# Performance work log

Measured on AMD Instinct MI355X. Metric: run time of the kernel, lower is better.

## Reference

```python
"""Hybrid bidirectional encoder trunk (2 layers), applied with the same weights to two request batches.

Inputs:  x_prompt (BATCH, SEQ, D_MODEL), x_sample (DEC_BATCH, DEC_SEQ, D_MODEL), plus weights.
Outputs: (y_prompt (BATCH, SEQ, D_MODEL), y_sample (DEC_BATCH, DEC_SEQ, D_MODEL)).

Each layer: h += 1/2 SwiGLU(RMSNorm(h)); h += Mixer(RMSNorm(h)); h += 1/2 SwiGLU(RMSNorm(h)).
Even layers: Mixer = [A: dilated sliding-window attention (mixture of dilations, ALiBi) ||
                      B: GQA with per-head RMS-normed q/k and 2-D axial rotary positions],
             one combined input projection, outputs concatenated into one output projection.
Odd layers:  Mixer = C: windowed (+-128) GQA with a learned per-head sink logit and ALiBi.
Final RMSNorm.
"""
import jax, jax.numpy as jnp
from jax import lax
import numpy as np

D_MODEL = 1024
BATCH = 1
SEQ = 16384
DEPTH = 2
DEC_BATCH = 4
DEC_SEQ = 4096

HEAD_DIM = 64
GRID_W = 64
BLOCK = 128
D_FF = 2816
EPS = 1e-6
NEG = -1e30
A_HEADS = 8
A_BRANCHES = ((128, 1), (512, 4), (2048, 16))
B_Q_HEADS = 8
B_KV_HEADS = 2
ROPE_THETA = 10000.0
C_Q_HEADS = 16
C_KV_HEADS = 4
C_WINDOW = 128

N_EVEN = (DEPTH + 1) // 2
N_ODD = DEPTH // 2
A_W = A_HEADS * HEAD_DIM
BQ_W = B_Q_HEADS * HEAD_DIM
BKV_W = B_KV_HEADS * HEAD_DIM
AB_COLS = 3 * A_W + BQ_W + 2 * BKV_W
AB_OUT = A_W + BQ_W
CQ_W = C_Q_HEADS * HEAD_DIM
CKV_W = C_KV_HEADS * HEAD_DIM
C_COLS = CQ_W + 2 * CKV_W


def alibi_slopes(n):
    return jnp.asarray(2.0 ** (-8.0 * (np.arange(n) + 1) / n), dtype=jnp.float32)


def rmsnorm(x, g):
    xf = x.astype(jnp.float32)
    y = xf * lax.rsqrt(jnp.mean(xf * xf, axis=-1, keepdims=True) + EPS)
    return (y * g.astype(jnp.float32)).astype(x.dtype)


def swiglu(x, w1, w3, w2):
    return (jax.nn.silu(x @ w1) * (x @ w3)) @ w2


def dilated_attention(q, k, v, slopes):
    """q,k,v: (B,T,H,Dh). Each branch gathers keys at offsets d*j, |d*j| <= window/2.
    Branch outputs are combined weighted by their softmax denominators."""
    bsz, T, H, Dh = q.shape
    nb = T // BLOCK
    scale = Dh ** -0.5
    offsets = [np.arange(-(w // (2 * d)), w // (2 * d) + 1) * d for (w, d) in A_BRANCHES]
    qb = q.reshape(bsz, nb, BLOCK, H, Dh).swapaxes(0, 1)
    starts = jnp.arange(nb) * BLOCK

    def one_block(args):
        qblk, start = args
        qf = qblk.astype(jnp.float32) * scale
        qpos = start + jnp.arange(BLOCK)
        ms, ls, os_ = [], [], []
        for off in offsets:
            off_j = jnp.asarray(off, dtype=jnp.int32)
            idx = qpos[:, None] + off_j[None, :]
            valid = (idx >= 0) & (idx < T)
            idxc = jnp.clip(idx, 0, T - 1)
            kg = jnp.take(k, idxc, axis=1).astype(jnp.float32)
            vg = jnp.take(v, idxc, axis=1).astype(jnp.float32)
            s = jnp.einsum('bqhd,bqkhd->bhqk', qf, kg)
            s = s - slopes[:, None, None] * jnp.abs(off_j.astype(jnp.float32))[None, None, :]
            s = jnp.where(valid[None, None], s, NEG)
            m = jnp.max(s, axis=-1, keepdims=True)
            p = jnp.exp(s - m)
            l = jnp.sum(p, axis=-1, keepdims=True)
            o = jnp.einsum('bhqk,bqkhd->bhqd', p, vg) / l
            ms.append(m); ls.append(l); os_.append(o)
        m_all = jnp.stack(ms)
        wgt = jnp.exp(m_all - jnp.max(m_all, axis=0, keepdims=True)) * jnp.stack(ls)
        out = jnp.sum(wgt * jnp.stack(os_), axis=0) / jnp.sum(wgt, axis=0)
        return out.transpose(0, 2, 1, 3)

    out = lax.map(one_block, (qb, starts))
    return out.swapaxes(0, 1).reshape(bsz, T, H, Dh)


def axial_rope(T):
    rows = T // GRID_W
    row = jnp.repeat(jnp.arange(rows), GRID_W).astype(jnp.float32)
    col = jnp.tile(jnp.arange(GRID_W), rows).astype(jnp.float32)
    half = HEAD_DIM // 2
    freqs = ROPE_THETA ** (-jnp.arange(0, half, 2, dtype=jnp.float32) / half)
    ang = jnp.concatenate([row[:, None] * freqs, col[:, None] * freqs], axis=-1)
    return jnp.cos(ang)[:, None, :], jnp.sin(ang)[:, None, :]


def apply_rope(x, cos, sin):
    xf = x.astype(jnp.float32)
    x1, x2 = xf[..., 0::2], xf[..., 1::2]
    r = jnp.stack([x1 * cos - x2 * sin, x1 * sin + x2 * cos], axis=-1)
    return r.reshape(xf.shape)


def global_gqa(q, k, v):
    """q: (B,T,Hq,Dh) f32, k,v: (B,T,Hkv,Dh). Dense bidirectional, 128-query blocks."""
    bsz, T, Hq, Dh = q.shape
    Hkv = k.shape[2]
    G = Hq // Hkv
    nb = T // BLOCK
    scale = Dh ** -0.5
    kf = k.astype(jnp.float32)
    vf = v.astype(jnp.float32)
    qb = (q * scale).reshape(bsz, nb, BLOCK, Hkv, G, Dh).swapaxes(0, 1)

    def one_block(qblk):
        s = jnp.einsum('bqhgd,bkhd->bhgqk', qblk, kf)
        p = jax.nn.softmax(s, axis=-1)
        return jnp.einsum('bhgqk,bkhd->bqhgd', p, vf)

    out = lax.map(one_block, qb)
    return out.swapaxes(0, 1).reshape(bsz, T, Hq, Dh)


def banded_sink_gqa(q, k, v, sinks, slopes):
    """q: (B,T,Hq,Dh), k,v: (B,T,Hkv,Dh); |t-s| <= C_WINDOW, ALiBi, per-head sink logit."""
    bsz, T, Hq, Dh = q.shape
    Hkv = k.shape[2]
    G = Hq // Hkv
    nb = T // BLOCK
    scale = Dh ** -0.5
    qb = q.astype(jnp.float32).reshape(bsz, nb, BLOCK, Hkv, G, Dh) * scale

    def band(x):
        xp = jnp.pad(x.astype(jnp.float32), ((0, 0), (BLOCK, BLOCK), (0, 0), (0, 0)))
        xp = xp.reshape(bsz, nb + 2, BLOCK, Hkv, Dh)
        return jnp.concatenate([xp[:, :-2], xp[:, 1:-1], xp[:, 2:]], axis=2)

    kw, vw = band(k), band(v)
    rel = (jnp.arange(3 * BLOCK) - BLOCK)[None, :] - jnp.arange(BLOCK)[:, None]
    kpos = (jnp.arange(nb) * BLOCK)[:, None] + jnp.arange(3 * BLOCK)[None, :] - BLOCK
    valid = (jnp.abs(rel)[None] <= C_WINDOW) & ((kpos >= 0) & (kpos < T))[:, None, :]
    s = jnp.einsum('bnqhgd,bnkhd->bnhgqk', qb, kw)
    s = s - slopes.reshape(Hkv, G)[:, :, None, None] * jnp.abs(rel).astype(jnp.float32)
    s = jnp.where(valid[None, :, None, None], s, NEG)
    sk = sinks.astype(jnp.float32).reshape(Hkv, G)[:, :, None, None]
    m = jnp.maximum(jnp.max(s, axis=-1, keepdims=True), sk)
    p = jnp.exp(s - m)
    denom = jnp.sum(p, axis=-1, keepdims=True) + jnp.exp(sk - m)
    o = jnp.einsum('bnhgqk,bnkhd->bnqhgd', p / denom, vw)
    return o.reshape(bsz, T, Hq, Dh)


def mixer_ab(u, w_in, w_out, q_gain, k_gain):
    bsz, T, _ = u.shape
    proj = u @ w_in
    splits = list(np.cumsum([A_W, A_W, A_W, BQ_W, BKV_W]))
    aq, ak, av, bq, bk, bv = jnp.split(proj, splits, axis=-1)
    shp = lambda t, h: t.reshape(bsz, T, h, HEAD_DIM)
    a_out = dilated_attention(shp(aq, A_HEADS), shp(ak, A_HEADS), shp(av, A_HEADS), alibi_slopes(A_HEADS))
    cos, sin = axial_rope(T)
    bqh = apply_rope(rmsnorm(shp(bq, B_Q_HEADS), q_gain), cos, sin)
    bkh = apply_rope(rmsnorm(shp(bk, B_KV_HEADS), k_gain), cos, sin)
    b_out = global_gqa(bqh, bkh, shp(bv, B_KV_HEADS))
    cat = jnp.concatenate([a_out.reshape(bsz, T, A_W), b_out.reshape(bsz, T, BQ_W)], axis=-1).astype(u.dtype)
    return cat @ w_out


def mixer_c(u, w_in, w_out, sinks):
    bsz, T, _ = u.shape
    proj = u @ w_in
    cq, ck, cv = jnp.split(proj, [CQ_W, CQ_W + CKV_W], axis=-1)
    o = banded_sink_gqa(cq.reshape(bsz, T, C_Q_HEADS, HEAD_DIM), ck.reshape(bsz, T, C_KV_HEADS, HEAD_DIM),
                        cv.reshape(bsz, T, C_KV_HEADS, HEAD_DIM), sinks, alibi_slopes(C_Q_HEADS))
    return o.reshape(bsz, T, CQ_W).astype(u.dtype) @ w_out


def trunk(x, norm_g, ffn_w1, ffn_w3, ffn_w2, ab_w_in, ab_w_out, ab_q_gain, ab_k_gain,
          c_w_in, c_w_out, c_sink, final_g):
    h = x
    for layer in range(DEPTH):
        h = h + 0.5 * swiglu(rmsnorm(h, norm_g[layer, 0]), ffn_w1[layer, 0], ffn_w3[layer, 0], ffn_w2[layer, 0])
        u = rmsnorm(h, norm_g[layer, 1])
        i = layer // 2
        if layer % 2 == 0:
            h = h + mixer_ab(u, ab_w_in[i], ab_w_out[i], ab_q_gain[i], ab_k_gain[i])
        else:
            h = h + mixer_c(u, c_w_in[i], c_w_out[i], c_sink[i])
        h = h + 0.5 * swiglu(rmsnorm(h, norm_g[layer, 2]), ffn_w1[layer, 1], ffn_w3[layer, 1], ffn_w2[layer, 1])
    return rmsnorm(h, final_g)


def setup_inputs(seed: int = 0) -> dict:
    key = jax.random.key(seed)
    ks = jax.random.split(key, 16)
    f32 = jnp.float32
    nrm = lambda k, shape, fan_in: jax.random.normal(k, shape, f32) * (fan_in ** -0.5)
    return {
        "x_prompt": jax.random.normal(ks[0], (BATCH, SEQ, D_MODEL), f32),
        "x_sample": jax.random.normal(ks[1], (DEC_BATCH, DEC_SEQ, D_MODEL), f32),
        "norm_g": 1.0 + 0.01 * jax.random.normal(ks[2], (DEPTH, 3, D_MODEL), f32),
        "ffn_w1": nrm(ks[3], (DEPTH, 2, D_MODEL, D_FF), D_MODEL),
        "ffn_w3": nrm(ks[4], (DEPTH, 2, D_MODEL, D_FF), D_MODEL),
        "ffn_w2": nrm(ks[5], (DEPTH, 2, D_FF, D_MODEL), D_FF),
        "ab_w_in": nrm(ks[6], (N_EVEN, D_MODEL, AB_COLS), D_MODEL),
        "ab_w_out": nrm(ks[7], (N_EVEN, AB_OUT, D_MODEL), AB_OUT),
        "ab_q_gain": 1.0 + 0.01 * jax.random.normal(ks[8], (N_EVEN, HEAD_DIM), f32),
        "ab_k_gain": 1.0 + 0.01 * jax.random.normal(ks[9], (N_EVEN, HEAD_DIM), f32),
        "c_w_in": nrm(ks[10], (N_ODD, D_MODEL, C_COLS), D_MODEL),
        "c_w_out": nrm(ks[11], (N_ODD, CQ_W, D_MODEL), CQ_W),
        "c_sink": jax.random.normal(ks[12], (N_ODD, C_Q_HEADS), f32),
        "final_g": 1.0 + 0.01 * jax.random.normal(ks[13], (D_MODEL,), f32),
    }


def reference(x_prompt, x_sample, norm_g, ffn_w1, ffn_w3, ffn_w2, ab_w_in, ab_w_out, ab_q_gain, ab_k_gain,
              c_w_in, c_w_out, c_sink, final_g):
    y_prompt = trunk(x_prompt, norm_g, ffn_w1, ffn_w3, ffn_w2, ab_w_in, ab_w_out, ab_q_gain, ab_k_gain,
                     c_w_in, c_w_out, c_sink, final_g)
    y_sample = trunk(x_sample, norm_g, ffn_w1, ffn_w3, ffn_w2, ab_w_in, ab_w_out, ab_q_gain, ab_k_gain,
                     c_w_in, c_w_out, c_sink, final_g)
    return (y_prompt, y_sample)
```

## Files before the change

### kernel.hip

```cpp
#include <hip/hip_runtime.h>
#include <hip/hip_cooperative_groups.h>
#include <cstdio>
namespace cg = cooperative_groups;

typedef unsigned short bf16_t;
typedef short bf16x8 __attribute__((ext_vector_type(8)));
typedef float f32x16 __attribute__((ext_vector_type(16)));
#define DI __device__ __forceinline__
#define OPAQUE_TID(v) int v = threadIdx.x; asm volatile("" : "+v"(v))
#define MFMA32(a, b, c) __builtin_amdgcn_mfma_f32_32x32x16_bf16((a), (b), (c), 0, 0, 0)

constexpr int NTOK = 32768, DM = 1024, DFF = 2816;
constexpr int PROMPT_T = 16384, SAMPLE_T = 4096;
constexpr float EPS = 1e-6f;
constexpr float LOG2E = 1.4426950408889634f;

constexpr size_t W_UPA = 0, W_DNA = 5767168, W_UPB = 8650752, W_DNB = 14417920, W_IN = 17301504, W_OUT = 19660800, W_TOTAL = 20709376;

struct Params {
  const float* x_prompt; const float* x_sample; const float* norm_g; const float* w1; const float* w3; const float* w2;
  const float* ab_w_in; const float* ab_w_out; const float* ab_qg; const float* ab_kg;
  const float* c_w_in; const float* c_w_out; const float* c_sink; const float* final_g;
  float* h; bf16_t* wts; bf16_t* xn; bf16_t* big; unsigned* bar;
  int ffn_chunks; int pad;
// ... 181 lines not shown
  const size_t tstep = 2 * hstep;
  const unsigned ldsw = (unsigned)wid * 1024u;
  const int aoff = lds_byte(wr * 64 + fr, fq * 8), boff = lds_byte(wc * 32 + fr, fq * 8);
#define PG8_SA(b, h) (((b) * 2 + (h)) * HTB)
#define PG8_SB(b, h) ((4 + (b) * 2 + (h)) * HTB)
#define PG8_STAGE(bufoff, gbase, voff) do { _Pragma("unroll") for (int _i = 0; _i < 2; ++_i) \
    __builtin_amdgcn_global_load_lds((const unsigned*)((const char*)(gbase) + (voff)[_i]), (PG8_LAS unsigned*)(lds + (bufoff) + ldsw + _i * 8192), 16, 0, 0); } while (0)
#define PG8_LDA(dst, b, h) do { _Pragma("unroll") for (int m = 0; m < 4; ++m) _Pragma("unroll") for (int k = 0; k < 2; ++k) dst[m][k] = *(const PG8_LAS bf16x8*)(lds + PG8_SA(b, h) + aoff + m * 2048 + k * 1024); } while (0)
#define PG8_LDB(dst, b, h) do { _Pragma("unroll") for (int n = 0; n < 2; ++n) _Pragma("unroll") for (int k = 0; k < 2; ++k) dst[n][k] = *(const PG8_LAS bf16x8*)(lds + PG8_SB(b, h) + boff + n * 2048 + k * 1024); } while (0)
#define PG8_MMA(ai, bj, At, Bt) do { __builtin_amdgcn_s_setprio(1); _Pragma("unroll") for (int m = 0; m < 4; ++m) _Pragma("unroll") for (int n = 0; n < 2; ++n) _Pragma("unroll") for (int k = 0; k < 2; ++k) \
    acc[ai][bj][m][n] = __builtin_amdgcn_mfma_f32_16x16x32_bf16(Bt[n][k], At[m][k], acc[ai][bj][m][n], 0, 0, 0); __builtin_amdgcn_s_setprio(0); } while (0)
#define PG8_WAIT_V(n) asm volatile("s_waitcnt vmcnt(" #n ")" ::: "memory")
#define PG8_WAIT_L(n) asm volatile("s_waitcnt lgkmcnt(" #n ")" ::: "memory")
#define PG8_BAR __builtin_amdgcn_s_barrier()
#define PG8_SCHED __builtin_amdgcn_sched_barrier(0)
  Unit cur, nxt; int ui = 0;
  if (!S.next(0, cur)) return;
  f32x4 acc[2][2][4][2];
  E.init(acc, cur, wr, wc, fr, fq);
  bf16x8 At[4][2], B0[2][2], B1[2][2];
  const char* cA = (const char*)gA + (size_t)cur.pm * tstep; const char* cB = (const char*)gBt + (size_t)cur.pn * tstep;
  PG8_STAGE(PG8_SB(0, 0), cB, voffB); PG8_STAGE(PG8_SA(0, 0), cA, voffA); PG8_STAGE(PG8_SB(0, 1), cB + hstep, voffB); PG8_STAGE(PG8_SA(0, 1), cA + hstep, voffA);
  if (wr == 1) PG8_BAR;
  PG8_WAIT_V(4); PG8_BAR;
  PG8_STAGE(PG8_SB(1, 0), cB + kstep, voffB); PG8_STAGE(PG8_SA(1, 0), cA + kstep, voffA); PG8_STAGE(PG8_SB(1, 1), cB + hstep + kstep, voffB);
  PG8_WAIT_V(6); PG8_BAR;
  for (;;) {
    const bool has_next = S.next(ui + 1, nxt);
    const char* nA = has_next ? (const char*)gA + (size_t)nxt.pm * tstep : cA; const char* nB = has_next ? (const char*)gBt + (size_t)nxt.pn * tstep : cB;
    for (int t = 0; t < nt; t += 2) {
      const bool last = (t == nt - 2);
      const char* a1 = cA + (size_t)(t + 1) * kstep;
      const char* a2 = last ? nA : cA + (size_t)(t + 2) * kstep; const char* b2 = last ? nB : cB + (size_t)(t + 2) * kstep;
      const char* a3 = a2 + kstep; const char* b3 = b2 + kstep;
      PG8_LDB(B0, 0, 0); PG8_SCHED; PG8_LDA(At, 0, 0); PG8_STAGE(PG8_SA(1, 1), a1 + hstep, voffA);
      PG8_WAIT_L(8); PG8_BAR; PG8_WAIT_L(0); PG8_MMA(0, 0, At, B0); PG8_BAR; PG8_SCHED;
      PG8_LDB(B1, 0, 1); PG8_STAGE(PG8_SB(0, 0), b2, voffB);
      PG8_BAR; PG8_WAIT_L(0); PG8_MMA(0, 1, At, B1); PG8_BAR;
      PG8_LDA(At, 0, 1); PG8_STAGE(PG8_SA(0, 0), a2, voffA);
      PG8_BAR; PG8_WAIT_L(0); PG8_MMA(1, 0, At, B0); PG8_BAR; PG8_SCHED;
      PG8_STAGE(PG8_SB(0, 1), b2 + hstep, voffB);
      PG8_WAIT_V(6); PG8_BAR; PG8_MMA(1, 1, At, B1); PG8_BAR;
      PG8_LDB(B0, 1, 0); PG8_SCHED; PG8_LDA(At, 1, 0); PG8_STAGE(PG8_SA(0, 1), a2 + hstep, voffA);
      PG8_WAIT_L(8); PG8_BAR; PG8_WAIT_L(0); PG8_MMA(0, 0, At, B0); PG8_BAR; PG8_SCHED;
      PG8_LDB(B1, 1, 1); PG8_STAGE(PG8_SB(1, 0), b3, voffB);
      PG8_BAR; PG8_WAIT_L(0); PG8_MMA(0, 1, At, B1); PG8_BAR;
      PG8_LDA(At, 1, 1); PG8_STAGE(PG8_SA(1, 0), a3, voffA);
      PG8_BAR; PG8_WAIT_L(0); PG8_MMA(1, 0, At, B0); PG8_BAR; PG8_SCHED;
      PG8_STAGE(PG8_SB(1, 1), b3 + hstep, voffB);
      PG8_WAIT_V(6); PG8_BAR; PG8_MMA(1, 1, At, B1); PG8_BAR;
    }
    E(acc, cur, wr, wc, fr, fq);
    if (!has_next) break;
    E.init(acc, nxt, wr, wc, fr, fq);
    cur = nxt; cA = nA; cB = nB; ++ui;
  }
  PG8_WAIT_V(0);
  if (wr == 0) PG8_BAR;
  PG8_BAR;
#undef PG8_SA
#undef PG8_SB
#undef PG8_STAGE
#undef PG8_LDA
#undef PG8_LDB
#undef PG8_MMA
#undef PG8_WAIT_V
#undef PG8_WAIT_L
#undef PG8_BAR
#undef PG8_SCHED
}

DI void bprep_phase(const Params& p) {
  OPAQUE_TID(tid);
  const int pi = tid & 31, tl = tid >> 5;
  const float fr = exp2f(-(float)((pi & 15) * 2) * (1.0f / 32.0f) * 13.287712379549449f);
  const float qg0 = p.ab_qg[2 * pi], qg1 = p.ab_qg[2 * pi + 1], kg0 = p.ab_kg[2 * pi], kg1 = p.ab_kg[2 * pi + 1];
  for (int t = blockIdx.x * 16 + tl; t < NTOK; t += gridDim.x * 16) {
    const int pos = (t < PROMPT_T) ? t : ((t - PROMPT_T) & (SAMPLE_T - 1));
    const float ang = (float)((pi < 16) ? (pos >> 6) : (pos & 63)) * fr;
    const float cs = __cosf(ang), sn = __sinf(ang);
    unsigned* rowp = (unsigned*)(p.big + (size_t)t * 2304);
#pragma unroll
    for (int hd = 0; hd < 10; ++hd) {
      const int col = (hd < 8) ? (1536 + hd * 64) : (2048 + (hd - 8) * 64);
      unsigned u = rowp[(col >> 1) + pi];
      float x1 = bflo(u), x2 = bfhi(u);
      float ss = x1 * x1 + x2 * x2;
#pragma unroll
      for (int o = 16; o > 0; o >>= 1) ss += __shfl_xor(ss, o);
      const float r = rsqrtf(ss * (1.0f / 64.0f) + EPS);
      x1 = x1 * r * ((hd < 8) ? qg0 : kg0); x2 = x2 * r * ((hd < 8) ? qg1 : kg1);
      rowp[(col >> 1) + pi] = pack2(x1 * cs - x2 * sn, x1 * sn + x2 * cs);
    }
  }
}

template <int MODE>
DI void naive_attn(const Params& p, const bf16_t* __restrict__ proj, int ld, int qoff, int koff, int voff, int nqh, int G, bf16_t* cat, int cat_off) {
  const int total = NTOK * nqh;
  for (int idx = blockIdx.x * 256 + threadIdx.x; idx < total; idx += gridDim.x * 256) {
    const int head = idx / NTOK, t = idx % NTOK, hk = head / G;
    const int seq_base = (t < PROMPT_T) ? 0 : (PROMPT_T + ((t - PROMPT_T) / SAMPLE_T) * SAMPLE_T);
    const int T = (t < PROMPT_T) ? PROMPT_T : SAMPLE_T;
    const int pos = t - seq_base;
    float q[64], o[64];
    { const uint4* qp = (const uint4*)(proj + (size_t)t * ld + qoff + head * 64);
#pragma unroll
      for (int c = 0; c < 8; ++c) { uint4 v = qp[c]; q[8*c] = bflo(v.x); q[8*c+1] = bfhi(v.x); q[8*c+2] = bflo(v.y); q[8*c+3] = bfhi(v.y); q[8*c+4] = bflo(v.z); q[8*c+5] = bfhi(v.z); q[8*c+6] = bflo(v.w); q[8*c+7] = bfhi(v.w); } }
#pragma unroll
    for (int d = 0; d < 64; ++d) o[d] = 0.f;
    float m = -1e30f, l = 0.f, slope = 0.f;
    if (MODE == 0) slope = exp2f(-(float)(head + 1));
    if (MODE == 2) { slope = exp2f(-0.5f * (float)(head + 1)); m = p.c_sink[head]; l = 1.f; }
    const int nkeys = (MODE == 0) ? 387 : (MODE == 1 ? T : 257);
    for (int j = 0; j < nkeys; ++j) {
      int off;
      if (MODE == 0) { const int br = j / 129, jj = j % 129 - 64; off = jj * (br == 0 ? 1 : (br == 1 ? 4 : 16)); }
      else if (MODE == 1) off = j - pos;
      else off = j - 128;
      const int kp = pos + off;
      if (kp < 0 || kp >= T) continue;
      const uint4* kptr = (const uint4*)(proj + (size_t)(seq_base + kp) * ld + koff + hk * 64);
      float s = 0.f;
#pragma unroll
      for (int c = 0; c < 8; ++c) { uint4 v = kptr[c];
        s += q[8*c] * bflo(v.x) + q[8*c+1] * bfhi(v.x) + q[8*c+2] * bflo(v.y) + q[8*c+3] * bfhi(v.y) + q[8*c+4] * bflo(v.z) + q[8*c+5] * bfhi(v.z) + q[8*c+6] * bflo(v.w) + q[8*c+7] * bfhi(v.w); }
      s *= 0.125f;
      if (MODE != 1) s -= slope * fabsf((float)off);
      const float mn = fmaxf(m, s); const float al = __expf(m - mn), pw = __expf(s - mn);
      m = mn; l = l * al + pw;
      const uint4* vptr = (const uint4*)(proj + (size_t)(seq_base + kp) * ld + voff + hk * 64);
#pragma unroll
      for (int c = 0; c < 8; ++c) { uint4 v = vptr[c];
        o[8*c] = o[8*c] * al + pw * bflo(v.x); o[8*c+1] = o[8*c+1] * al + pw * bfhi(v.x); o[8*c+2] = o[8*c+2] * al + pw * bflo(v.y); o[8*c+3] = o[8*c+3] * al + pw * bfhi(v.y);
        o[8*c+4] = o[8*c+4] * al + pw * bflo(v.z); o[8*c+5] = o[8*c+5] * al + pw * bfhi(v.z); o[8*c+6] = o[8*c+6] * al + pw * bflo(v.w); o[8*c+7] = o[8*c+7] * al + pw * bfhi(v.w); }
    }
    const float inv = 1.f / l;
    uint4* op = (uint4*)(cat + (size_t)t * DM + cat_off + head * 64);
#pragma unroll
    for (int c = 0; c < 8; ++c) { uint4 v; v.x = pack2(o[8*c] * inv, o[8*c+1] * inv); v.y = pack2(o[8*c+2] * inv, o[8*c+3] * inv); v.z = pack2(o[8*c+4] * inv, o[8*c+5] * inv); v.w = pack2(o[8*c+6] * inv, o[8*c+7] * inv); op[c] = v; }
  }
}

typedef short s16x4 __attribute__((ext_vector_type(4)));
typedef __attribute__((address_space(3))) s16x4* lds_s16x4_ptr;
DI s16x4 vtr(const char* p) { return __builtin_amdgcn_ds_read_tr16_b64_v4i16((lds_s16x4_ptr)p); }

template <int MODE, int NQ>
DI void attn_unit(const bf16_t* __restrict__ proj, int ld, int seq_base, int kt0, int kt1, int koff, int voff,
                  int q0w, int qoff, int ooff, float slope2, float sink2, bf16_t* __restrict__ cat, char* lds) {
  OPAQUE_TID(tid);
  const int lane = tid & 63, wave = tid >> 6, r32 = lane & 31, hh = lane >> 5;
  constexpr float C2 = 0.125f * LOG2E;
  bf16x8 qf[NQ][4];
#pragma unroll
  for (int nq = 0; nq < NQ; ++nq) { const bf16_t* qp = proj + (size_t)(seq_base + q0w + 32 * nq + r32) * ld + qoff + hh * 8;
#pragma unroll
    for (int ks = 0; ks < 4; ++ks) qf[nq][ks] = *(const bf16x8*)(qp + ks * 16); }
  f32x16 o[NQ][2];
  float m2[NQ], l[NQ];
#pragma unroll
  for (int nq = 0; nq < NQ; ++nq) { m2[nq] = (MODE == 2) ? sink2 : -1e30f; l[nq] = 0.f;
#pragma unroll
    for (int r = 0; r < 16; ++r) { o[nq][0][r] = 0.f; o[nq][1][r] = 0.f; } }
  const int skey = wave * 8 + (lane & 7), sc = lane >> 3;
  const bf16_t* kg = proj + (size_t)(seq_base + skey) * ld + koff + sc * 8;
  const bf16_t* vg = proj + (size_t)(seq_base + skey) * ld + voff + sc * 8;
  const int kw = sc * 1024 + skey * 16, vw = 16384 + (sc >> 2) * 4096 + skey * 64 + (sc & 3) * 16;
  uint4 rk0, rv0;
  { const size_t go = (size_t)kt0 * 64 * ld; rk0 = *(const uint4*)(kg + go); rv0 = *(const uint4*)(vg + go); }
  *(uint4*)(lds + kw) = rk0; *(uint4*)(lds + vw) = rv0;
  __syncthreads();
  const int kfo = hh * 1024 + r32 * 16;
  const int vfo = 16384 + (4 * hh + ((lane & 15) >> 2)) * 64 + ((lane >> 4) & 1) * 32 + (lane & 3) * 8;
  for (int kt = kt0; kt < kt1; ++kt) {
    const int buf = (kt - kt0) & 1;
    if (kt + 1 < kt1) { const size_t go = (size_t)(kt + 1) * 64 * ld; rk0 = *(const uint4*)(kg + go); rv0 = *(const uint4*)(vg + go); }
    bool active = true;
    if (MODE == 0) active = (kt * 64 + 63 >= q0w - 1024) && (kt * 64 <= q0w + 32 * NQ - 1 + 1024);
    const bool far = (MODE == 0) && ((kt * 64 > q0w + 32 * NQ - 1 + 256) || (kt * 64 + 63 < q0w - 256));
    if (active) {
      const char* kb_ = lds + buf * 8192 + kfo;
      f32x16 s[NQ][2];
#pragma unroll
      for (int nq = 0; nq < NQ; ++nq)
#pragma unroll
        for (int r = 0; r < 16; ++r) { s[nq][0][r] = 0.f; s[nq][1][r] = 0.f; }
#pragma unroll
      for (int ks = 0; ks < 4; ++ks) {
        const bf16x8 k0 = *(const bf16x8*)(kb_ + ks * 2048), k1 = *(const bf16x8*)(kb_ + ks * 2048 + 512);
#pragma unroll
        for (int nq = 0; nq < NQ; ++nq) { s[nq][0] = MFMA32(k0, qf[nq][ks], s[nq][0]); s[nq][1] = MFMA32(k1, qf[nq][ks], s[nq][1]); }
      }
      bf16x8 pf[NQ][4];
#pragma unroll
      for (int nq = 0; nq < NQ; ++nq) {
        f32x16& s0 = s[nq][0]; f32x16& s1 = s[nq][1];
        float mx = -1e30f;
        float cw0[(MODE == 0) ? 16 : 1], cw1[(MODE == 0) ? 16 : 1];
        if (MODE == 1) {
#pragma unroll
          for (int r = 0; r < 16; r += 2) mx = fmaxf(fmaxf(mx, fmaxf(s0[r], s0[r + 1])), fmaxf(s1[r], s1[r + 1]));
          mx *= C2;
        } else {
          const int d0 = kt * 64 + 4 * hh - (q0w + 32 * nq + r32);
#pragma unroll
          for (int r = 0; r < 16; ++r) {
            const int oa = d0 + (r & 3) + 8 * (r >> 2), ob = oa + 32;
            const int aa = oa < 0 ? -oa : oa, ab = ob < 0 ? -ob : ob;
            float va = fmaf(s0[r], C2, -slope2 * (float)aa), vb = fmaf(s1[r], C2, -slope2 * (float)ab);
            if (MODE == 0) {
              if (far) {
                va = ((oa & 15) == 0 && aa <= 1024) ? va : -1e30f; vb = ((oa & 15) == 0 && ab <= 1024) ? vb : -1e30f;
              } else {
                const int ca = (aa <= 64 ? 1 : 0) + (((oa & 3) == 0 && aa <= 256) ? 1 : 0) + (((oa & 15) == 0 && aa <= 1024) ? 1 : 0);
                const int cb = (ab <= 64 ? 1 : 0) + (((ob & 3) == 0 && ab <= 256) ? 1 : 0) + (((ob & 15) == 0 && ab <= 1024) ? 1 : 0);
                cw0[r] = (float)ca; cw1[r] = (float)cb;
                va = ca ? va : -1e30f; vb = cb ? vb : -1e30f;
              }
            } else {
              va = (aa <= 128) ? va : -1e30f; vb = (ab <= 128) ? vb : -1e30f;
            }
            s0[r] = va; s1[r] = vb; mx = fmaxf(mx, fmaxf(va, vb));
          }
        }
        mx = fmaxf(mx, __shfl_xor(mx, 32));
        const float mn = fmaxf(m2[nq], mx);
        if (__any(mn > m2[nq])) {
          const float alpha = __builtin_amdgcn_exp2f(m2[nq] - mn);
          l[nq] *= alpha;
#pragma unroll
          for (int r = 0; r < 16; ++r) { o[nq][0][r] *= alpha; o[nq][1][r] *= alpha; }
        }
        m2[nq] = mn;
        float ls = 0.f;
#pragma unroll
        for (int r = 0; r < 16; ++r) {
          float pa, pb;
          if (MODE == 1) { pa = __builtin_amdgcn_exp2f(fmaf(s0[r], C2, -mn)); pb = __builtin_amdgcn_exp2f(fmaf(s1[r], C2, -mn)); }
          else { pa = __builtin_amdgcn_exp2f(s0[r] - mn); pb = __builtin_amdgcn_exp2f(s1[r] - mn); }
          if (MODE == 0 && !far) { pa *= cw0[r]; pb *= cw1[r]; }
          s0[r] = pa; s1[r] = pb; ls += pa + pb;
        }
        l[nq] += ls;
#pragma unroll
        for (int ks = 0; ks < 4; ++ks) {
          uint4 t4;
          const int rb = 8 * (ks & 1);
          if (ks < 2) { t4.x = pack2(s0[rb], s0[rb + 1]); t4.y = pack2(s0[rb + 2], s0[rb + 3]); t4.z = pack2(s0[rb + 4], s0[rb + 5]); t4.w = pack2(s0[rb + 6], s0[rb + 7]); }
          else { t4.x = pack2(s1[rb], s1[rb + 1]); t4.y = pack2(s1[rb + 2], s1[rb + 3]); t4.z = pack2(s1[rb + 4], s1[rb + 5]); t4.w = pack2(s1[rb + 6], s1[rb + 7]); }
          pf[nq][ks] = __builtin_bit_cast(bf16x8, t4);
        }
      }
      const char* vb_ = lds + buf * 8192 + vfo;
#pragma unroll
      for (int ks = 0; ks < 4; ++ks) {
        const s16x4 a0 = vtr(vb_ + ks * 1024), a1 = vtr(vb_ + ks * 1024 + 512);
        const s16x4 b0 = vtr(vb_ + 4096 + ks * 1024), b1 = vtr(vb_ + 4096 + ks * 1024 + 512);
        const bf16x8 v0 = __builtin_shufflevector(a0, a1, 0, 1, 2, 3, 4, 5, 6, 7);
        const bf16x8 v1 = __builtin_shufflevector(b0, b1, 0, 1, 2, 3, 4, 5, 6, 7);
#pragma unroll
        for (int nq = 0; nq < NQ; ++nq) { o[nq][0] = MFMA32(v0, pf[nq][ks], o[nq][0]); o[nq][1] = MFMA32(v1, pf[nq][ks], o[nq][1]); }
      }
    }
    if (kt + 1 < kt1) { char* wb = lds + (buf ^ 1) * 8192; *(uint4*)(wb + kw) = rk0; *(uint4*)(wb + vw) = rv0; }
    __syncthreads();
  }
#pragma unroll
  for (int nq = 0; nq < NQ; ++nq) {
    float lt = l[nq] + __shfl_xor(l[nq], 32);
    if (MODE == 2) lt += __builtin_amdgcn_exp2f(sink2 - m2[nq]);
    const float inv = 1.f / lt;
    bf16_t* op = cat + (size_t)(seq_base + q0w + 32 * nq + r32) * DM + ooff + 4 * hh;
#pragma unroll
    for (int g = 0; g < 4; ++g) {
      uint2 a, b;
      a.x = pack2(o[nq][0][4 * g] * inv, o[nq][0][4 * g + 1] * inv); a.y = pack2(o[nq][0][4 * g + 2] * inv, o[nq][0][4 * g + 3] * inv);
      b.x = pack2(o[nq][1][4 * g] * inv, o[nq][1][4 * g + 1] * inv); b.y = pack2(o[nq][1][4 * g + 2] * inv, o[nq][1][4 * g + 3] * inv);
      *(uint2*)(op + 8 * g) = a; *(uint2*)(op + 32 + 8 * g) = b;
    }
  }
}

DI void attn_phase_l0(const Params& p, char* lds) {
  OPAQUE_TID(tid0);
  const int wave = tid0 >> 6;
  for (int u = blockIdx.x; u < 1536; u += gridDim.x) {
    if (u < 512) {
      int seq_base, T, kvh, qt;
      if (u < 256) { seq_base = 0; T = PROMPT_T; kvh = u >> 7; qt = u & 127; }
      else { const int v = u - 256; seq_base = PROMPT_T + (v >> 6) * SAMPLE_T; T = SAMPLE_T; kvh = (v >> 5) & 1; qt = v & 31; }
      const int head = kvh * 4 + (wave & 3);
      attn_unit<1, 2>(p.big, 2304, seq_base, 0, T >> 6, 2048 + kvh * 64, 2176 + kvh * 64, qt * 128 + (wave >> 2) * 64, 1536 + head * 64, 512 + head * 64, 0.f, 0.f, p.xn, lds);
    } else {
      const int v = u - 512, head = v >> 7, tok0 = (v & 127) * 256;
      const int seq_base = (tok0 < PROMPT_T) ? 0 : (PROMPT_T + ((tok0 - PROMPT_T) / SAMPLE_T) * SAMPLE_T);
      const int T = (tok0 < PROMPT_T) ? PROMPT_T : SAMPLE_T;
      const int q0b = tok0 - seq_base;
      int kt0 = (q0b - 1024) >> 6; if (kt0 < 0) kt0 = 0;
      int kt1 = ((q0b + 255 + 1024) >> 6) + 1; if (kt1 > (T >> 6)) kt1 = T >> 6;
      attn_unit<0, 1>(p.big, 2304, seq_base, kt0, kt1, 512 + head * 64, 1024 + head * 64, q0b + wave * 32, head * 64, head * 64,
                   exp2f(-(float)(head + 1)) * LOG2E, 0.f, p.xn, lds);
    }
  }
}

DI void attn_phase_l1(const Params& p, char* lds) {
  OPAQUE_TID(tid0);
  const int wave = tid0 >> 6;
  for (int u = blockIdx.x; u < 2048; u += gridDim.x) {
    const int kvh = u >> 9, tok0 = (u & 511) * 64;
    const int seq_base = (tok0 < PROMPT_T) ? 0 : (PROMPT_T + ((tok0 - PROMPT_T) / SAMPLE_T) * SAMPLE_T);
    const int T = (tok0 < PROMPT_T) ? PROMPT_T : SAMPLE_T;
    const int q0 = tok0 - seq_base, head = kvh * 4 + (wave & 3);
    int kt0 = (q0 - 128) >> 6; if (kt0 < 0) kt0 = 0;
    int kt1 = ((q0 + 63 + 128) >> 6) + 1; if (kt1 > (T >> 6)) kt1 = T >> 6;
    attn_unit<2, 1>(p.big, 1536, seq_base, kt0, kt1, 1024 + kvh * 64, 1280 + kvh * 64, q0 + (wave >> 2) * 32, head * 64, head * 64,
                 exp2f(-0.5f * (float)(head + 1)) * LOG2E, p.c_sink[head] * LOG2E, p.xn, lds);
  }
}

#define XB_TMO      128
#define XB_XCNT(j)  (256  + 64 * (j))
#define XB_XSUB(j)  (1280 + 64 * (j))
#define XB_XGEN(j)  (2304 + 64 * (j))
#define XB_TOP      3328
#define XB_TOPGEN   3392
#define XCD_BAR_WORDS 3456
#define XB_SPIN_CAP (1u << 22)
DI unsigned xb_ld(unsigned* p) { return __hip_atomic_load(p, __ATOMIC_RELAXED, __HIP_MEMORY_SCOPE_AGENT); }
DI unsigned xb_add(unsigned* p, unsigned v) { return __hip_atomic_fetch_add(p, v, __ATOMIC_RELAXED, __HIP_MEMORY_SCOPE_AGENT); }
DI unsigned xb_xcc_id() { return (unsigned)__builtin_amdgcn_s_getreg((3 << 11) | 20) & 0xFu; }
#define XB_SPIN(cond, bar) do { unsigned _sp = 0; while (cond) { __builtin_amdgcn_s_sleep(1); \
    if ((++_sp & 255u) == 0u) { if (xb_ld(&(bar)[XB_TMO])) break; if (_sp > XB_SPIN_CAP) { atomicAdd(&(bar)[XB_TMO], 1u); break; } } } } while (0)
struct XcdBarrier { unsigned* bar; unsigned x; volatile unsigned* st; };
DI void xcd_barrier_complete(unsigned* bar, unsigned x, unsigned& nloc, unsigned& nx) {
  const unsigned G = gridDim.x;
  unsigned sum, cnt, mine, sp = 0u;
  for (;;) {
    sum = 0u; cnt = 0u; mine = 0u;
#pragma unroll
    for (unsigned j = 0; j < 16; ++j) { const unsigned c = xb_ld(&bar[XB_XCNT(j)]); sum += c; cnt += (c > 0u) ? 1u : 0u; mine = (j == x) ? c : mine; }
    if (sum == G) break;
    __builtin_amdgcn_s_sleep(1);
    if ((++sp & 255u) == 0u) { if (xb_ld(&bar[XB_TMO])) break; if (sp > XB_SPIN_CAP) { atomicAdd(&bar[XB_TMO], 1u); break; } }
  }
  nloc = mine > 0u ? mine : 1u; nx = cnt > 0u ? cnt : 1u;
}
DI void xcd_barrier(const XcdBarrier& b) {
  asm volatile("s_waitcnt vmcnt(0)" ::: "memory");
  __syncthreads();
  if (threadIdx.x == 0) {
    unsigned* bar = b.bar;
    __builtin_amdgcn_s_waitcnt(0);
    unsigned nloc = b.st[0], nx = b.st[1];
    if (nloc == 0u) { xcd_barrier_complete(bar, b.x, nloc, nx); b.st[0] = nloc; b.st[1] = nx; }
    const unsigned old = xb_add(&bar[XB_XSUB(b.x)], 1u);
    const unsigned gen = old / nloc;
    if (old + 1u == (gen + 1u) * nloc) {
      __builtin_amdgcn_fence(__ATOMIC_RELEASE, "agent");
      asm volatile("s_waitcnt vmcnt(0)" ::: "memory");
      const unsigned og = xb_add(&bar[XB_TOP], 1u);
      const unsigned tg = og / nx;
      if (og + 1u == (tg + 1u) * nx) xb_add(&bar[XB_TOPGEN], 1u);
      else XB_SPIN(xb_ld(&bar[XB_TOPGEN]) == tg, bar);
      __builtin_amdgcn_fence(__ATOMIC_ACQUIRE, "agent");
      xb_add(&bar[XB_XGEN(b.x)], 1u);
      asm volatile("s_waitcnt vmcnt(0)" ::: "memory");
    } else {
      XB_SPIN(xb_ld(&bar[XB_XGEN(b.x)]) == gen, bar);
      __builtin_amdgcn_fence(__ATOMIC_ACQUIRE, "agent");
      asm volatile("s_waitcnt vmcnt(0)" ::: "memory");
    }
  }
  __syncthreads();
}

__global__ void __launch_bounds__(512) fwd_megakernel(Params p) {
  cg::grid_group grid = cg::this_grid();
  __shared__ __attribute__((aligned(1024))) char lds[2 * STAGE_B + 16];
  volatile unsigned* bst = (volatile unsigned*)(lds + 2 * STAGE_B);
  if (threadIdx.x < 2) bst[threadIdx.x] = 0u;
  __syncthreads();
  XcdBarrier xb; xb.bar = p.bar; xb.x = xb_xcc_id(); xb.st = bst;
  if (threadIdx.x == 0) (void)xb_add(&p.bar[XB_XCNT(xb.x)], 1u);
  convert_phase(p, 0, (float*)lds);
  norm_phase(p, 0, p.norm_g);
  grid.sync();
  for (int layer = 0; layer < 2; ++layer) {
    for (int f = 0; f < 2; ++f) {
      if (f == 1) {
        if (layer == 0) gemm_phase(p.xn, p.wts + W_IN, NTOK, 2304, DM, EpiProj{p.big, 2304}, lds);
        else gemm_phase(p.xn, p.wts + W_IN, NTOK, 1536, DM, EpiProj{p.big, 1536}, lds);
        xcd_barrier(xb);
        if (layer == 0) {
          bprep_phase(p);
          xcd_barrier(xb);
          attn_phase_l0(p, lds);
        } else {
          attn_phase_l1(p, lds);
        }
        xcd_barrier(xb);
        gemm_phase(p.xn, p.wts + W_OUT, NTOK, DM, DM, EpiResid{p.h, 1.0f}, lds);
        xcd_barrier(xb);
        norm_phase(p, 1, p.norm_g + (layer * 3 + 2) * DM);
        xcd_barrier(xb);
      }
      const int rows = NTOK / p.ffn_chunks;
      for (int c = 0; c < p.ffn_chunks; ++c) {
        gemm_phase(p.xn + (size_t)c * rows * DM, p.wts + (f ? W_UPB : W_UPA), rows, 2 * DFF, DM, EpiUp{p.big}, lds);
        xcd_barrier(xb);
        gemm_phase(p.big, p.wts + (f ? W_DNB : W_DNA), rows, DM, DFF, EpiResid{p.h + (size_t)c * rows * DM, 0.5f}, lds);
        xcd_barrier(xb);
      }
      if (f == 0) { norm_phase(p, 1, p.norm_g + (layer * 3 + 1) * DM); xcd_barrier(xb); }
    }
    if (layer == 0) { convert_phase(p, 1, (float*)lds); norm_phase(p, 1, p.norm_g + 3 * DM); xcd_barrier(xb); }
  }
  norm_phase(p, 2, p.final_g);
}
// ... 33 lines not shown
```

Baseline: 4.590 ms.

## Pipeline attention K/V loads via direct-to-LDS ring buffer and stagger wave groups

Replaces the register-staged double buffer for K/V tiles with global_load_lds direct-to-LDS loads into a 6-slot ring, issued 4 tiles ahead and waited on with explicit vmcnt and barriers. The dilated-attention mask and ALiBi bias, with log2 branch-count weights, are precomputed into an LDS lookup table, replacing the per-element integer mask logic. The upper four waves run PV one tile behind QK/softmax so that matrix and softmax work from different waves can overlap. The costs are more LDS use, a dependence on PG8_LAS being defined elsewhere, and hand-written waitcnt counts that must match the number of loads in flight.

```diff
diff --git a/kernel.hip b/kernel.hip
--- a/kernel.hip
+++ b/kernel.hip
@@ -357,6 +357,7 @@
   OPAQUE_TID(tid);
   const int lane = tid & 63, wave = tid >> 6, r32 = lane & 31, hh = lane >> 5;
   constexpr float C2 = 0.125f * LOG2E;
+  constexpr int NS = 6;
   bf16x8 qf[NQ][4];
 #pragma unroll
   for (int nq = 0; nq < NQ; ++nq) { const bf16_t* qp = proj + (size_t)(seq_base + q0w + 32 * nq + r32) * ld + qoff + hh * 8;
@@ -368,109 +369,127 @@
   for (int nq = 0; nq < NQ; ++nq) { m2[nq] = (MODE == 2) ? sink2 : -1e30f; l[nq] = 0.f;
 #pragma unroll
     for (int r = 0; r < 16; ++r) { o[nq][0][r] = 0.f; o[nq][1][r] = 0.f; } }
-  const int skey = wave * 8 + (lane & 7), sc = lane >> 3;
-  const bf16_t* kg = proj + (size_t)(seq_base + skey) * ld + koff + sc * 8;
-  const bf16_t* vg = proj + (size_t)(seq_base + skey) * ld + voff + sc * 8;
-  const int kw = sc * 1024 + skey * 16, vw = 16384 + (sc >> 2) * 4096 + skey * 64 + (sc & 3) * 16;
-  uint4 rk0, rv0;
-  { const size_t go = (size_t)kt0 * 64 * ld; rk0 = *(const uint4*)(kg + go); rv0 = *(const uint4*)(vg + go); }
-  *(uint4*)(lds + kw) = rk0; *(uint4*)(lds + vw) = rv0;
-  __syncthreads();
+  PG8_LAS unsigned char* L = (PG8_LAS unsigned char*)lds;
+  const bf16_t* kg = proj + (size_t)(seq_base + lane) * ld + koff + wave * 8;
+  const bf16_t* vg = proj + (size_t)(seq_base + (wave & 3) * 16 + (lane >> 2)) * ld + voff + ((wave >> 2) * 4 + (lane & 3)) * 8;
+  const unsigned sdst = (unsigned)__builtin_amdgcn_readfirstlane(wave * 1024);
+#define ATT_ISSUE(tile, slot) do { const size_t go_ = (size_t)(tile) * 64 * ld; \
+    __builtin_amdgcn_global_load_lds((const unsigned*)(kg + go_), (PG8_LAS unsigned*)(L + (slot) * 16384 + sdst), 16, 0, 0); \
+    __builtin_amdgcn_global_load_lds((const unsigned*)(vg + go_), (PG8_LAS unsigned*)(L + (slot) * 16384 + 8192 + sdst), 16, 0, 0); } while (0)
+  const int ktl = kt1 - 1;
+  constexpr int TAB_OFF = 6 * 16384, TAB_N = 2560, TAB_ZERO = 1280;
+  if (MODE == 0) {
+    float* tab = (float*)(lds + TAB_OFF);
+    for (int e = tid; e < TAB_N; e += 512) {
+      const int oo = e - TAB_ZERO, aa = oo < 0 ? -oo : oo;
+      const int c = (aa <= 64 ? 1 : 0) + (((oo & 3) == 0 && aa <= 256) ? 1 : 0) + (((oo & 15) == 0 && aa <= 1024) ? 1 : 0);
+      tab[e] = c ? (-slope2 * (float)aa + (c == 1 ? 0.f : (c == 2 ? 1.f : 1.5849625007f))) : -1e30f;
+    }
+  }
+  ATT_ISSUE(kt0, 0); ATT_ISSUE((kt0 + 1 < ktl ? kt0 + 1 : ktl), 1); ATT_ISSUE((kt0 + 2 < ktl ? kt0 + 2 : ktl), 2); ATT_ISSUE((kt0 + 3 < ktl ? kt0 + 3 : ktl), 3);
+  asm volatile("s_waitcnt vmcnt(6) lgkmcnt(0)\n\ts_barrier" ::: "memory");
   const int kfo = hh * 1024 + r32 * 16;
-  const int vfo = 16384 + (4 * hh + ((lane & 15) >> 2)) * 64 + ((lane >> 4) & 1) * 32 + (lane & 3) * 8;
-  for (int kt = kt0; kt < kt1; ++kt) {
-    const int buf = (kt - kt0) & 1;
-    if (kt + 1 < kt1) { const size_t go = (size_t)(kt + 1) * 64 * ld; rk0 = *(const uint4*)(kg + go); rv0 = *(const uint4*)(vg + go); }
-    bool active = true;
-    if (MODE == 0) active = (kt * 64 + 63 >= q0w - 1024) && (kt * 64 <= q0w + 32 * NQ - 1 + 1024);
-    const bool far = (MODE == 0) && ((kt * 64 > q0w + 32 * NQ - 1 + 256) || (kt * 64 + 63 < q0w - 256));
-    if (active) {
-      const char* kb_ = lds + buf * 8192 + kfo;
-      f32x16 s[NQ][2];
-#pragma unroll
-      for (int nq = 0; nq < NQ; ++nq)
-#pragma unroll
-        for (int r = 0; r < 16; ++r) { s[nq][0][r] = 0.f; s[nq][1][r] = 0.f; }
-#pragma unroll
-      for (int ks = 0; ks < 4; ++ks) {
-        const bf16x8 k0 = *(const bf16x8*)(kb_ + ks * 2048), k1 = *(const bf16x8*)(kb_ + ks * 2048 + 512);
-#pragma unroll
-        for (int nq = 0; nq < NQ; ++nq) { s[nq][0] = MFMA32(k0, qf[nq][ks], s[nq][0]); s[nq][1] = MFMA32(k1, qf[nq][ks], s[nq][1]); }
-      }
-      bf16x8 pf[NQ][4];
-#pragma unroll
-      for (int nq = 0; nq < NQ; ++nq) {
-        f32x16& s0 = s[nq][0]; f32x16& s1 = s[nq][1];
-        float mx = -1e30f;
-        float cw0[(MODE == 0) ? 16 : 1], cw1[(MODE == 0) ? 16 : 1];
-        if (MODE == 1) {
-#pragma unroll
-          for (int r = 0; r < 16; r += 2) mx = fmaxf(fmaxf(mx, fmaxf(s0[r], s0[r + 1])), fmaxf(s1[r], s1[r + 1]));
-          mx *= C2;
-        } else {
-          const int d0 = kt * 64 + 4 * hh - (q0w + 32 * nq + r32);
-#pragma unroll
-          for (int r = 0; r < 16; ++r) {
-            const int oa = d0 + (r & 3) + 8 * (r >> 2), ob = oa + 32;
-            const int aa = oa < 0 ? -oa : oa, ab = ob < 0 ? -ob : ob;
-            float va = fmaf(s0[r], C2, -slope2 * (float)aa), vb = fmaf(s1[r], C2, -slope2 * (float)ab);
-            if (MODE == 0) {
-              if (far) {
-                va = ((oa & 15) == 0 && aa <= 1024) ? va : -1e30f; vb = ((oa & 15) == 0 && ab <= 1024) ? vb : -1e30f;
-              } else {
-                const int ca = (aa <= 64 ? 1 : 0) + (((oa & 3) == 0 && aa <= 256) ? 1 : 0) + (((oa & 15) == 0 && aa <= 1024) ? 1 : 0);
-                const int cb = (ab <= 64 ? 1 : 0) + (((ob & 3) == 0 && ab <= 256) ? 1 : 0) + (((ob & 15) == 0 && ab <= 1024) ? 1 : 0);
-                cw0[r] = (float)ca; cw1[r] = (float)cb;
-                va = ca ? va : -1e30f; vb = cb ? vb : -1e30f;
-              }
-            } else {
-              va = (aa <= 128) ? va : -1e30f; vb = (ab <= 128) ? vb : -1e30f;
-            }
-            s0[r] = va; s1[r] = vb; mx = fmaxf(mx, fmaxf(va, vb));
-          }
+  const int vfo = 8192 + (4 * hh + ((lane & 15) >> 2)) * 64 + ((lane >> 4) & 1) * 32 + (lane & 3) * 8;
+  const bool g2 = wave >= 4;
+  f32x16 s[NQ][2];
+  bf16x8 pf[NQ][4];
+  auto tile_active = [&](int kt) -> bool { return (MODE != 0) || ((kt * 64 + 63 >= q0w - 1024) && (kt * 64 <= q0w + 32 * NQ - 1 + 1024)); };
+  auto QK = [&](int slot) {
+    const char* kb_ = lds + slot * 16384 + kfo;
+#pragma unroll
+    for (int nq = 0; nq < NQ; ++nq)
+#pragma unroll
+      for (int r = 0; r < 16; ++r) { s[nq][0][r] = 0.f; s[nq][1][r] = 0.f; }
+#pragma unroll
+    for (int ks = 0; ks < 4; ++ks) {
+      const bf16x8 k0 = *(const bf16x8*)(kb_ + ks * 2048), k1 = *(const bf16x8*)(kb_ + ks * 2048 + 512);
+#pragma unroll
+      for (int nq = 0; nq < NQ; ++nq) { s[nq][0] = MFMA32(k0, qf[nq][ks], s[nq][0]); s[nq][1] = MFMA32(k1, qf[nq][ks], s[nq][1]); }
+    }
+  };
+  auto SM = [&](int kt) {
+#pragma unroll
+    for (int nq = 0; nq < NQ; ++nq) {
+      f32x16& s0 = s[nq][0]; f32x16& s1 = s[nq][1];
+      float mx = -1e30f;
+      if (MODE == 1) {
+#pragma unroll
+        for (int r = 0; r < 16; r += 2) mx = fmaxf(fmaxf(mx, fmaxf(s0[r], s0[r + 1])), fmaxf(s1[r], s1[r + 1]));
+        mx *= C2;
+      } else if (MODE == 0) {
+        const float* tb = (const float*)(lds + TAB_OFF) + (kt * 64 + 4 * hh - (q0w + 32 * nq + r32) + TAB_ZERO);
+#pragma unroll
+        for (int r = 0; r < 16; ++r) {
+          const float va = fmaf(s0[r], C2, tb[(r & 3) + 8 * (r >> 2)]), vb = fmaf(s1[r], C2, tb[(r & 3) + 8 * (r >> 2) + 32]);
+          s0[r] = va; s1[r] = vb; mx = fmaxf(mx, fmaxf(va, vb));
         }
-        mx = fmaxf(mx, __shfl_xor(mx, 32));
-        const float mn = fmaxf(m2[nq], mx);
-        if (__any(mn > m2[nq])) {
-          const float alpha = __builtin_amdgcn_exp2f(m2[nq] - mn);
-          l[nq] *= alpha;
-#pragma unroll
-          for (int r = 0; r < 16; ++r) { o[nq][0][r] *= alpha; o[nq][1][r] *= alpha; }
-        }
-        m2[nq] = mn;
-        float ls = 0.f;
+      } else {
+        const int d0 = kt * 64 + 4 * hh - (q0w + 32 * nq + r32);
 #pragma unroll
         for (int r = 0; r < 16; ++r) {
-          float pa, pb;
-          if (MODE == 1) { pa = __builtin_amdgcn_exp2f(fmaf(s0[r], C2, -mn)); pb = __builtin_amdgcn_exp2f(fmaf(s1[r], C2, -mn)); }
-          else { pa = __builtin_amdgcn_exp2f(s0[r] - mn); pb = __builtin_amdgcn_exp2f(s1[r] - mn); }
-          if (MODE == 0 && !far) { pa *= cw0[r]; pb *= cw1[r]; }
-          s0[r] = pa; s1[r] = pb; ls += pa + pb;
-        }
-        l[nq] += ls;
-#pragma unroll
-        for (int ks = 0; ks < 4; ++ks) {
-          uint4 t4;
-          const int rb = 8 * (ks & 1);
-          if (ks < 2) { t4.x = pack2(s0[rb], s0[rb + 1]); t4.y = pack2(s0[rb + 2], s0[rb + 3]); t4.z = pack2(s0[rb + 4], s0[rb + 5]); t4.w = pack2(s0[rb + 6], s0[rb + 7]); }
-          else { t4.x = pack2(s1[rb], s1[rb + 1]); t4.y = pack2(s1[rb + 2], s1[rb + 3]); t4.z = pack2(s1[rb + 4], s1[rb + 5]); t4.w = pack2(s1[rb + 6], s1[rb + 7]); }
-          pf[nq][ks] = __builtin_bit_cast(bf16x8, t4);
+          const int oa = d0 + (r & 3) + 8 * (r >> 2), ob = oa + 32;
+          const int aa = oa < 0 ? -oa : oa, ab = ob < 0 ? -ob : ob;
+          float va = fmaf(s0[r], C2, -slope2 * (float)aa), vb = fmaf(s1[r], C2, -slope2 * (float)ab);
+          va = (aa <= 128) ? va : -1e30f; vb = (ab <= 128) ? vb : -1e30f;
+          s0[r] = va; s1[r] = vb; mx = fmaxf(mx, fmaxf(va, vb));
         }
       }
-      const char* vb_ = lds + buf * 8192 + vfo;
+      mx = fmaxf(mx, __shfl_xor(mx, 32));
+      const float mn = fmaxf(m2[nq], mx);
+      if (__any(mn > m2[nq])) {
+        const float alpha = __builtin_amdgcn_exp2f(m2[nq] - mn);
+        l[nq] *= alpha;
+#pragma unroll
+        for (int r = 0; r < 16; ++r) { o[nq][0][r] *= alpha; o[nq][1][r] *= alpha; }
+      }
+      m2[nq] = mn;
+      float ls = 0.f;
+#pragma unroll
+      for (int r = 0; r < 16; ++r) {
+        float pa, pb;
+        if (MODE == 1) { pa = __builtin_amdgcn_exp2f(fmaf(s0[r], C2, -mn)); pb = __builtin_amdgcn_exp2f(fmaf(s1[r], C2, -mn)); }
+        else { pa = __builtin_amdgcn_exp2f(s0[r] - mn); pb = __builtin_amdgcn_exp2f(s1[r] - mn); }
+        s0[r] = pa; s1[r] = pb; ls += pa + pb;
+      }
+      l[nq] += ls;
 #pragma unroll
       for (int ks = 0; ks < 4; ++ks) {
-        const s16x4 a0 = vtr(vb_ + ks * 1024), a1 = vtr(vb_ + ks * 1024 + 512);
-        const s16x4 b0 = vtr(vb_ + 4096 + ks * 1024), b1 = vtr(vb_ + 4096 + ks * 1024 + 512);
-        const bf16x8 v0 = __builtin_shufflevector(a0, a1, 0, 1, 2, 3, 4, 5, 6, 7);
-        const bf16x8 v1 = __builtin_shufflevector(b0, b1, 0, 1, 2, 3, 4, 5, 6, 7);
-#pragma unroll
-        for (int nq = 0; nq < NQ; ++nq) { o[nq][0] = MFMA32(v0, pf[nq][ks], o[nq][0]); o[nq][1] = MFMA32(v1, pf[nq][ks], o[nq][1]); }
+        uint4 t4;
+        const int rb = 8 * (ks & 1);
+        if (ks < 2) { t4.x = pack2(s0[rb], s0[rb + 1]); t4.y = pack2(s0[rb + 2], s0[rb + 3]); t4.z = pack2(s0[rb + 4], s0[rb + 5]); t4.w = pack2(s0[rb + 6], s0[rb + 7]); }
+        else { t4.x = pack2(s1[rb], s1[rb + 1]); t4.y = pack2(s1[rb + 2], s1[rb + 3]); t4.z = pack2(s1[rb + 4], s1[rb + 5]); t4.w = pack2(s1[rb + 6], s1[rb + 7]); }
+        pf[nq][ks] = __builtin_bit_cast(bf16x8, t4);
       }
     }
-    if (kt + 1 < kt1) { char* wb = lds + (buf ^ 1) * 8192; *(uint4*)(wb + kw) = rk0; *(uint4*)(wb + vw) = rv0; }
-    __syncthreads();
-  }
+  };
+  auto PV = [&](int slot) {
+    const char* vb_ = lds + slot * 16384 + vfo;
+#pragma unroll
+    for (int ks = 0; ks < 4; ++ks) {
+      const s16x4 a0 = vtr(vb_ + ks * 1024), a1 = vtr(vb_ + ks * 1024 + 512);
+      const s16x4 b0 = vtr(vb_ + 4096 + ks * 1024), b1 = vtr(vb_ + 4096 + ks * 1024 + 512);
+      const bf16x8 v0 = __builtin_shufflevector(a0, a1, 0, 1, 2, 3, 4, 5, 6, 7);
+      const bf16x8 v1 = __builtin_shufflevector(b0, b1, 0, 1, 2, 3, 4, 5, 6, 7);
+#pragma unroll
+      for (int nq = 0; nq < NQ; ++nq) { o[nq][0] = MFMA32(v0, pf[nq][ks], o[nq][0]); o[nq][1] = MFMA32(v1, pf[nq][ks], o[nq][1]); }
+    }
+  };
+  int slot = 0, sp = 0;
+  for (int kt = kt0; kt < kt1; ++kt) {
+    { const int tn = (kt + 4 < ktl) ? kt + 4 : ktl; int s4 = slot + 4; if (s4 >= NS) s4 -= NS; ATT_ISSUE(tn, s4); }
+    const bool act = tile_active(kt);
+    if (!g2) {
+      if (act) { QK(slot); SM(kt); PV(slot); }
+    } else {
+      if (kt > kt0 && tile_active(kt - 1)) PV(sp);
+      if (act) { QK(slot); SM(kt); }
+    }
+    asm volatile("s_waitcnt vmcnt(6) lgkmcnt(0)\n\ts_barrier" ::: "memory");
+    sp = slot; slot = (slot + 1 == NS) ? 0 : slot + 1;
+  }
+  if (g2 && tile_active(ktl)) PV(sp);
+  asm volatile("s_waitcnt vmcnt(0)\n\ts_barrier" ::: "memory");
+#undef ATT_ISSUE
 #pragma unroll
   for (int nq = 0; nq < NQ; ++nq) {
     float lt = l[nq] + __shfl_xor(l[nq], 32);
```

Measured after the change: 4.389 ms. -4.4%, faster.
